# Optimization experiments

Measured on AMD Instinct MI355X. Metric: run time of the kernel, lower is better.

## Reference

```python
"""Hybrid interleaved decoder trunk: DEPTH layers alternating two token mixers.

Even layers: differential attention (Diff-Transformer) with ALiBi, headwise RMSNorm
and a Mamba-style SiLU gate path. Odd layers: chunked causal spatial-gating MLP
(gMLP SGU over 128-position chunks, 8 channel groups) with a Mamba-style SiLU gate
path. Each layer: x += mixer(rmsnorm(x)); x += sigmoid(x W_g) * (p[i] W_p).
Final RMSNorm.

Inputs: x (BATCH, SEQ, D_MODEL) f32, p (DEPTH, BATCH, SEQ, 256) f32, weights.
Output: (BATCH, SEQ, D_MODEL).
"""
import math
import jax, jax.numpy as jnp
from jax import lax
import numpy as np

D_MODEL = 1024
BATCH = 8
SEQ = 4096
DEPTH = 4

N_MIXERS = 2
ATTN_HEADS = 8
ATTN_HEAD_DIM = D_MODEL // (2 * ATTN_HEADS)
ATTN_V_DIM = 2 * ATTN_HEAD_DIM
ATTN_WIDTH = ATTN_HEADS * ATTN_V_DIM
ATTN_IN = 4 * ATTN_WIDTH
Q_BLOCK = 128
LAMBDA_STD = 0.1
SGU_EXPAND = 2
SGU_WIDTH = SGU_EXPAND * D_MODEL
SGU_GROUPS = 8
SGU_GROUP_DIM = SGU_WIDTH // SGU_GROUPS
SGU_IN = 3 * SGU_WIDTH
CHUNK = 128
PLE_DIM = 256

N_ATTN_LAYERS = (DEPTH + 1) // 2
N_SGU_LAYERS = DEPTH // 2
NORM_EPS = 1e-6
SUBLN_EPS = 1e-5
LN_EPS = 1e-5


def rms_norm(x, g, eps=NORM_EPS):
    xf = x.astype(jnp.float32)
    y = xf * lax.rsqrt(jnp.mean(xf * xf, axis=-1, keepdims=True) + eps)
    return (y * g.astype(jnp.float32)).astype(x.dtype)


def layer_norm(x, g, b, eps=LN_EPS):
    xf = x.astype(jnp.float32)
    mu = jnp.mean(xf, axis=-1, keepdims=True)
    xc = xf - mu
    var = jnp.mean(xc * xc, axis=-1, keepdims=True)
    y = xc * lax.rsqrt(var + eps) * g.astype(jnp.float32) + b.astype(jnp.float32)
    return y.astype(x.dtype)


def alibi_slopes(n_heads):
    return jnp.asarray(2.0 ** (-8.0 * np.arange(1, n_heads + 1) / n_heads), dtype=jnp.float32)


def diff_attention_mixer(h, w_in, lam_q1, lam_k1, lam_q2, lam_k2, subln_g, w_out, lambda_init):
    B, S, _ = h.shape
    H, dh, dv = ATTN_HEADS, ATTN_HEAD_DIM, ATTN_V_DIM
    z = h @ w_in
    q, k, v, gate = jnp.split(z, 4, axis=-1)
    q = q.reshape(B, S, H, 2, dh)
    k = k.reshape(B, S, H, 2, dh)
    q1, q2 = q[..., 0, :], q[..., 1, :]
    k1, k2 = k[..., 0, :], k[..., 1, :]
    v = v.reshape(B, S, H, dv)
    f32 = jnp.float32
    lam = (jnp.exp(jnp.sum(lam_q1.astype(f32) * lam_k1.astype(f32)))
           - jnp.exp(jnp.sum(lam_q2.astype(f32) * lam_k2.astype(f32))) + lambda_init)
    slopes = alibi_slopes(H)
    scale = dh ** -0.5
    key_pos = jnp.arange(S)
    n_blocks = S // Q_BLOCK

    def block(i):
        start = i * Q_BLOCK
        qb1 = lax.dynamic_slice_in_dim(q1, start, Q_BLOCK, axis=1)
        qb2 = lax.dynamic_slice_in_dim(q2, start, Q_BLOCK, axis=1)
        qpos = start + jnp.arange(Q_BLOCK)
        dist = (qpos[:, None] - key_pos[None, :]).astype(f32)
        causal = dist >= 0
        bias = -slopes[:, None, None] * dist[None]

        def probs(qb, kk):
            s = jnp.einsum('bqhd,bkhd->bhqk', qb, kk).astype(f32) * scale + bias
            s = jnp.where(causal, s, -jnp.inf)
            return jax.nn.softmax(s, axis=-1)

        a = probs(qb1, k1) - lam * probs(qb2, k2)
        return jnp.einsum('bhqk,bkhd->bqhd', a.astype(v.dtype), v)

    o = lax.map(block, jnp.arange(n_blocks))
    o = jnp.moveaxis(o, 0, 1).reshape(B, S, H, dv)
    o = rms_norm(o, subln_g, SUBLN_EPS) * (1.0 - lambda_init)
    o = o.reshape(B, S, ATTN_WIDTH) * jax.nn.silu(gate)
    return o @ w_out


def sgu_mixer(h, w_in, ln_g, ln_b, w_s, b_s, w_out):
    B, S, _ = h.shape
    z = h @ w_in
    uv = jax.nn.gelu(z[..., :2 * SGU_WIDTH], approximate=False)
    gate = z[..., 2 * SGU_WIDTH:]
    u, v = jnp.split(uv, 2, axis=-1)
    v = layer_norm(v, ln_g, ln_b)
    v = v.reshape(B, S // CHUNK, CHUNK, SGU_GROUPS, SGU_GROUP_DIM)
    causal = jnp.tril(jnp.ones((CHUNK, CHUNK), dtype=w_s.dtype))
    mixed = (jnp.einsum('gts,bcsgd->bctgd', w_s * causal, v)
             + b_s.T[:, :, None])
    y = u * mixed.reshape(B, S, SGU_WIDTH) * jax.nn.silu(gate)
    return y @ w_out


def setup_inputs(seed: int = 0) -> dict:
    key = jax.random.key(seed)
    ks = jax.random.split(key, 24)
    nrm = jax.random.normal
    D = D_MODEL
    na, ns = N_ATTN_LAYERS, N_SGU_LAYERS
    return {
        "x": nrm(ks[0], (BATCH, SEQ, D), jnp.float32),
        "p": nrm(ks[1], (DEPTH, BATCH, SEQ, PLE_DIM), jnp.float32),
        "attn_norm": 1.0 + 0.02 * nrm(ks[2], (na, D), jnp.float32),
        "attn_w_in": nrm(ks[3], (na, D, ATTN_IN), jnp.float32) * D ** -0.5,
        "attn_lam_q1": LAMBDA_STD * nrm(ks[4], (na, ATTN_HEAD_DIM), jnp.float32),
        "attn_lam_k1": LAMBDA_STD * nrm(ks[5], (na, ATTN_HEAD_DIM), jnp.float32),
        "attn_lam_q2": LAMBDA_STD * nrm(ks[6], (na, ATTN_HEAD_DIM), jnp.float32),
        "attn_lam_k2": LAMBDA_STD * nrm(ks[7], (na, ATTN_HEAD_DIM), jnp.float32),
        "attn_subln": 1.0 + 0.02 * nrm(ks[8], (na, ATTN_V_DIM), jnp.float32),
        "attn_w_out": nrm(ks[9], (na, ATTN_WIDTH, D), jnp.float32) * ATTN_WIDTH ** -0.5,
        "sgu_norm": 1.0 + 0.02 * nrm(ks[10], (ns, D), jnp.float32),
        "sgu_w_in": nrm(ks[11], (ns, D, SGU_IN), jnp.float32) * D ** -0.5,
        "sgu_ln_g": 1.0 + 0.02 * nrm(ks[12], (ns, SGU_WIDTH), jnp.float32),
        "sgu_ln_b": 0.02 * nrm(ks[13], (ns, SGU_WIDTH), jnp.float32),
        "sgu_w_s": nrm(ks[14], (ns, SGU_GROUPS, CHUNK, CHUNK), jnp.float32) * CHUNK ** -0.5,
        "sgu_b_s": 1.0 + 0.02 * nrm(ks[15], (ns, SGU_GROUPS, CHUNK), jnp.float32),
        "sgu_w_out": nrm(ks[16], (ns, SGU_WIDTH, D), jnp.float32) * SGU_WIDTH ** -0.5,
        "ple_proj": nrm(ks[17], (DEPTH, PLE_DIM, D), jnp.float32) * PLE_DIM ** -0.5,
        "ple_gate": nrm(ks[18], (DEPTH, D, D), jnp.float32) * D ** -0.5,
        "final_norm": 1.0 + 0.02 * nrm(ks[19], (D,), jnp.float32),
    }


def reference(x, p, attn_norm, attn_w_in, attn_lam_q1, attn_lam_k1, attn_lam_q2, attn_lam_k2,
              attn_subln, attn_w_out, sgu_norm, sgu_w_in, sgu_ln_g, sgu_ln_b, sgu_w_s, sgu_b_s,
              sgu_w_out, ple_proj, ple_gate, final_norm):
    for i in range(DEPTH):
        j = i // N_MIXERS
        if i % N_MIXERS == 0:
            lambda_init = 0.8 - 0.6 * math.exp(-0.3 * i)
            h = rms_norm(x, attn_norm[j])
            x = x + diff_attention_mixer(h, attn_w_in[j], attn_lam_q1[j], attn_lam_k1[j],
                                         attn_lam_q2[j], attn_lam_k2[j], attn_subln[j],
                                         attn_w_out[j], lambda_init)
        else:
            h = rms_norm(x, sgu_norm[j])
            x = x + sgu_mixer(h, sgu_w_in[j], sgu_ln_g[j], sgu_ln_b[j], sgu_w_s[j],
                              sgu_b_s[j], sgu_w_out[j])
        x = x + (p[i] @ ple_proj[i]) * jax.nn.sigmoid(x @ ple_gate[i])
    return rms_norm(x, final_norm)
```

## Files before the change

### kernel.hip

```cpp
#include <hip/hip_runtime.h>
#include <hip/hip_cooperative_groups.h>
#include <cstdio>
#include <cstdint>
namespace cg = cooperative_groups;

#define DI __device__ __forceinline__
typedef unsigned short bf16_t;
typedef short bf16x8 __attribute__((ext_vector_type(8)));
typedef short s16x4 __attribute__((ext_vector_type(4)));
typedef float f32x2 __attribute__((ext_vector_type(2)));
typedef float f32x4 __attribute__((ext_vector_type(4)));
typedef float f32x16 __attribute__((ext_vector_type(16)));
typedef __bf16 bf16x2v __attribute__((ext_vector_type(2)));
typedef unsigned u32x2 __attribute__((ext_vector_type(2)));
typedef unsigned u32x4 __attribute__((ext_vector_type(4)));

constexpr int T_ = 32768, S_ = 4096;
constexpr size_t MiB = 1024 * 1024;
constexpr size_t OFF_XB = 0, OFF_BIG = 64 * MiB, OFF_WIN = 448 * MiB, OFF_WOA = 460 * MiB, OFF_WOS = 464 * MiB, OFF_WP = 472 * MiB,
                 OFF_WG = 474 * MiB, OFF_PB = 482 * MiB, OFF_SS = 498 * MiB, OFF_VST = OFF_SS + 512 * 1024, OFF_WSB = OFF_VST + 2 * MiB;
constexpr int LDS_BYTES = 128 * 1024;
#define LOG2E 1.4426950408889634f

struct Params {
    const float *x, *p, *attn_norm, *attn_w_in, *lq1, *lk1, *lq2, *lk2, *subln, *attn_w_out, *sgu_norm, *sgu_w_in, *ln_g, *ln_b, *w_s, *b_s,
        *sgu_w_out, *ple_proj, *ple_gate, *final_norm;
    float* out;
    char* ws;
    float lam_init0, lam_init2;
};

DI int otid() { int t = threadIdx.x; asm volatile("" : "+v"(t)); return t; }
DI unsigned pk2(float a, float b) { f32x2 v = {a, b}; return __builtin_bit_cast(unsigned, __builtin_convertvector(v, bf16x2v)); }
DI bf16_t f2bf(float a) { return (bf16_t)(pk2(a, 0.f) & 0xffffu); }
DI float bflo(unsigned u) { return __uint_as_float(u << 16); }
DI float bfhi(unsigned u) { return __uint_as_float(u & 0xffff0000u); }
DI float sigmoidf_(float x) { return __builtin_amdgcn_rcpf(1.f + __builtin_amdgcn_exp2f(-x * LOG2E)); }
DI float siluf_(float x) { return x * sigmoidf_(x); }
DI f32x2 gelu_pk(f32x2 v) {
    const f32x2 av = __builtin_elementwise_abs(v), d = av * 0.2316418882f + 1.0f;
    f32x2 t; t.x = __builtin_amdgcn_rcpf(d.x); t.y = __builtin_amdgcn_rcpf(d.y);
    f32x2 q = t * 0.5307027145f + (-0.7265760135f); q = q * t + 0.7107068705f; q = q * t + (-0.142248368f); q = q * t + 0.127414796f; q = q * t;
    const f32x2 s = (v * v) * (-0.72134752044f);
    f32x2 e; e.x = __builtin_amdgcn_exp2f(s.x); e.y = __builtin_amdgcn_exp2f(s.y);
    const f32x2 m = v * (q * e), r = v - m;
    f32x2 o; o.x = v.x < 0.f ? m.x : r.x; o.y = v.y < 0.f ? m.y : r.y; return o;
}
DI int fxr(int row) { return ((row & 3) << 2) | ((row >> 2) & 3); }

DI void conv_T(const float* src, int K, int N, bf16_t* dst, const float* gain, int nscale, float cs, char* ldsc) {
    float* lds = (float*)ldsc;
    const int tilesN = N / 64, ntile = (K / 64) * tilesN;
    for (int ti = blockIdx.x; ti < ntile; ti += gridDim.x) {
        const int tk = ti / tilesN, tn = ti % tilesN; const int tx = otid();
        __syncthreads();
#pragma unroll
        for (int i = 0; i < 8; ++i) {
            const int e = tx + i * 512, kk = e >> 6, nn = e & 63;
            float v = src[(size_t)(tk * 64 + kk) * N + tn * 64 + nn];
            if (gain) v *= gain[tk * 64 + kk];
            if (tn * 64 + nn < nscale) v *= cs;
            lds[kk * 65 + nn] = v;
        }
        __syncthreads();
#pragma unroll
        for (int i = 0; i < 8; ++i) {
            const int e = tx + i * 512, nn = e >> 6, kk = e & 63;
            dst[(size_t)(tn * 64 + nn) * K + tk * 64 + kk] = f2bf(lds[kk * 65 + nn]);
        }
    }
}
DI void conv_flat(const float* src, bf16_t* dst, size_t n) {
    const size_t nch = n / 8;
    const int tx = otid();
    for (size_t c = (size_t)blockIdx.x * 512 + tx; c < nch; c += (size_t)gridDim.x * 512) {
        const f32x4 a = *(const f32x4*)(src + c * 8), b = *(const f32x4*)(src + c * 8 + 4);
        u32x4 w; w.x = pk2(a[0], a[1]); w.y = pk2(a[2], a[3]); w.z = pk2(b[0], b[1]); w.w = pk2(b[2], b[3]);
        *(u32x4*)(dst + c * 8) = w;
    }
}

template <class Epi>
DI void gemm_tile(const bf16_t* A, int lda, const bf16_t* Bt, int ldb, int K, int pm, int pn, char* lds, const Epi& epi) {
    int tid_ = threadIdx.x; asm volatile("" : "+v"(tid_));
    const int tid = tid_, wid = tid >> 6, lane = tid & 63, wr = wid >> 2, wc = wid & 3, fr = lane & 15, fq = lane >> 4;
    f32x4 acc[2][2][4][2];
#pragma unroll
    for (int a = 0; a < 2; ++a)
#pragma unroll
        for (int b = 0; b < 2; ++b)
#pragma unroll
            for (int m = 0; m < 4; ++m)
#pragma unroll
                for (int n = 0; n < 2; ++n) acc[a][b][m][n] = (f32x4){0.f, 0.f, 0.f, 0.f};
    const bf16_t* Ab = A + (size_t)pm * 256 * lda;
    const bf16_t* Bb = Bt + (size_t)pn * 256 * ldb;
    char* sA = lds; char* sB = lds + 32768;
    const int nt = K / 64;
#pragma unroll 1
    for (int kt = 0; kt < nt; ++kt) {
        __syncthreads();
#pragma unroll
        for (int i = 0; i < 4; ++i) {
            const int c = tid + i * 512, r = c >> 3, ch = c & 7;
            const u32x4 va = *(const u32x4*)(Ab + (size_t)r * lda + kt * 64 + ch * 8);
            const u32x4 vb = *(const u32x4*)(Bb + (size_t)r * ldb + kt * 64 + ch * 8);
            *(u32x4*)(sA + r * 128 + ((ch ^ (r & 7)) << 4)) = va;
            *(u32x4*)(sB + r * 128 + ((ch ^ (r & 7)) << 4)) = vb;
        }
        __syncthreads();
#pragma unroll
        for (int ai = 0; ai < 2; ++ai) {
            bf16x8 At[4][2];
#pragma unroll
            for (int m = 0; m < 4; ++m)
#pragma unroll
                for (int k = 0; k < 2; ++k) { const int row = ai * 128 + wr * 64 + m * 16 + fr, ch = k * 4 + fq; At[m][k] = *(const bf16x8*)(sA + row * 128 + ((ch ^ (row & 7)) << 4)); }
#pragma unroll
            for (int bj = 0; bj < 2; ++bj) {
                bf16x8 Bf[2][2];
#pragma unroll
                for (int n = 0; n < 2; ++n)
#pragma unroll
                    for (int k = 0; k < 2; ++k) { const int row = bj * 128 + wc * 32 + n * 16 + fr, ch = k * 4 + fq; Bf[n][k] = *(const bf16x8*)(sB + row * 128 + ((ch ^ (row & 7)) << 4)); }
#pragma unroll
                for (int m = 0; m < 4; ++m)
#pragma unroll
                    for (int n = 0; n < 2; ++n)
#pragma unroll
                        for (int k = 0; k < 2; ++k) acc[ai][bj][m][n] = __builtin_amdgcn_mfma_f32_16x16x32_bf16(Bf[n][k], At[m][k], acc[ai][bj][m][n], 0, 0, 0);
            }
        }
    }
    epi(acc, pm, pn, wr, wc, fr, fq, lds);
}

#define EPI_ARGS const f32x4 (&acc)[2][2][4][2], int pm, int pn, int wr, int wc, int fr, int fq, char* lds
#define ROW_OF(ai, m) (pm * 256 + (ai) * 128 + wr * 64 + (m) * 16 + fr)
#define COL_OF(bj, n) (pn * 256 + (bj) * 128 + wc * 32 + (n) * 16 + fq * 4)
DI float rs_from_ss(const float* ss, int row) { const f32x4 s = *(const f32x4*)(ss + (size_t)row * 4); return rsqrtf((s[0] + s[1] + s[2] + s[3]) * (1.f / 1024.f) + 1e-6f); }
DI void st_bf4(bf16_t* p, f32x4 v) { u32x2 w; w.x = pk2(v[0], v[1]); w.y = pk2(v[2], v[3]); *(u32x2*)p = w; }

template <int NV, class Sink>
DI void tile_row_reduce(float (&vals)[8][NV], int wr, int wc, int fr, int fq, char* lds, Sink sink) {
#pragma unroll
    for (int i = 0; i < 8; ++i)
#pragma unroll
        for (int q = 0; q < NV; ++q) { float v = vals[i][q]; v += __shfl_xor(v, 16); v += __shfl_xor(v, 32); vals[i][q] = v; }
    float* red = (float*)lds;
    __syncthreads();
    if (fq == 0) {
#pragma unroll
        for (int i = 0; i < 8; ++i) { const int R = (i >> 2) * 128 + wr * 64 + (i & 3) * 16 + fr;
#pragma unroll
            for (int q = 0; q < NV; ++q) red[(wc * 256 + R) * NV + q] = vals[i][q]; }
    }
    __syncthreads();
    const int tx = otid();
    if (tx < 256) {
        const int R = tx; float o[NV];
#pragma unroll
        for (int q = 0; q < NV; ++q) o[q] = red[(0 * 256 + R) * NV + q] + red[(1 * 256 + R) * NV + q] + red[(2 * 256 + R) * NV + q] + red[(3 * 256 + R) * NV + q];
        sink(R, o);
    }
}

struct EpiQKVG {
    bf16_t* out; const float* ss;
    DI void operator()(EPI_ARGS) const {
#pragma unroll
        for (int ai = 0; ai < 2; ++ai)
#pragma unroll
            for (int m = 0; m < 4; ++m) { const int row = ROW_OF(ai, m); const float rs = rs_from_ss(ss, row);
#pragma unroll
                for (int bj = 0; bj < 2; ++bj)
#pragma unroll
                    for (int n = 0; n < 2; ++n) st_bf4(out + (size_t)row * 4096 + COL_OF(bj, n), acc[ai][bj][m][n] * rs); }
    }
};
struct EpiSguIn {
    bf16_t* z; const float* ss; float* vst;
    DI void operator()(EPI_ARGS) const {
        const bool do_gelu = pn < 16, do_stats = (pn >= 8) && (pn < 16);
        float vals[8][2];
#pragma unroll
        for (int ai = 0; ai < 2; ++ai)
#pragma unroll
            for (int m = 0; m < 4; ++m) { const int row = ROW_OF(ai, m); const float rs = rs_from_ss(ss, row); float s1 = 0.f, s2 = 0.f;
#pragma unroll
                for (int bj = 0; bj < 2; ++bj)
#pragma unroll
                    for (int n = 0; n < 2; ++n) { f32x4 v = acc[ai][bj][m][n] * rs;
                        if (do_gelu) { const f32x2 a = gelu_pk((f32x2){v[0], v[1]}), b = gelu_pk((f32x2){v[2], v[3]}); v = (f32x4){a.x, a.y, b.x, b.y}; }
                        s1 += (v[0] + v[1]) + (v[2] + v[3]); s2 += (v[0] * v[0] + v[1] * v[1]) + (v[2] * v[2] + v[3] * v[3]);
                        st_bf4(z + (size_t)row * 6144 + COL_OF(bj, n), v); }
                vals[ai * 4 + m][0] = s1; vals[ai * 4 + m][1] = s2; }
        if (do_stats) {
            float* vp = vst; const int pmm = pm, pnn = pn;
            tile_row_reduce<2>(vals, wr, wc, fr, fq, lds, [=](int R, const float (&o)[2]) { float* d = vp + (size_t)(pmm * 256 + R) * 16 + (pnn - 8) * 2; d[0] = o[0]; d[1] = o[1]; });
        }
    }
};
struct EpiRes {
    const float* xin; float* xr; bf16_t* xb; int ldxb;
    DI void operator()(EPI_ARGS) const {
#pragma unroll
        for (int ai = 0; ai < 2; ++ai)
#pragma unroll
            for (int m = 0; m < 4; ++m) { const int row = ROW_OF(ai, m);
#pragma unroll
                for (int bj = 0; bj < 2; ++bj)
#pragma unroll
                    for (int n = 0; n < 2; ++n) { const int col = COL_OF(bj, n); const f32x4 v = *(const f32x4*)(xin + (size_t)row * 1024 + col) + acc[ai][bj][m][n];
                        *(f32x4*)(xr + (size_t)row * 1024 + col) = v; st_bf4(xb + (size_t)row * ldxb + col, v); } }
    }
};
struct EpiE {
    bf16_t* e; int lde;
    DI void operator()(EPI_ARGS) const {
#pragma unroll
        for (int ai = 0; ai < 2; ++ai)
#pragma unroll
            for (int m = 0; m < 4; ++m) { const int row = ROW_OF(ai, m);
#pragma unroll
                for (int bj = 0; bj < 2; ++bj)
#pragma unroll
                    for (int n = 0; n < 2; ++n) st_bf4(e + (size_t)row * lde + COL_OF(bj, n), acc[ai][bj][m][n]); }
    }
};
struct EpiGate {
    float* xr; const bf16_t* e; int lde; bf16_t* xb; float* ss;
    DI void operator()(EPI_ARGS) const {
        float vals[8][1];
#pragma unroll
        for (int ai = 0; ai < 2; ++ai)
#pragma unroll
            for (int m = 0; m < 4; ++m) { const int row = ROW_OF(ai, m); float s2 = 0.f;
#pragma unroll
                for (int bj = 0; bj < 2; ++bj)
#pragma unroll
                    for (int n = 0; n < 2; ++n) { const int col = COL_OF(bj, n);
                        const f32x4 xm = *(const f32x4*)(xr + (size_t)row * 1024 + col); const u32x2 ew = *(const u32x2*)(e + (size_t)row * lde + col);
                        const f32x4 g = acc[ai][bj][m][n]; f32x4 v;
                        v[0] = xm[0] + bflo(ew.x) * sigmoidf_(g[0]); v[1] = xm[1] + bfhi(ew.x) * sigmoidf_(g[1]);
                        v[2] = xm[2] + bflo(ew.y) * sigmoidf_(g[2]); v[3] = xm[3] + bfhi(ew.y) * sigmoidf_(g[3]);
                        s2 += (v[0] * v[0] + v[1] * v[1]) + (v[2] * v[2] + v[3] * v[3]);
                        *(f32x4*)(xr + (size_t)row * 1024 + col) = v; st_bf4(xb + (size_t)row * 1024 + col, v); }
                vals[ai * 4 + m][0] = s2; }
        float* sp = ss; const int pmm = pm, pnn = pn;
        tile_row_reduce<1>(vals, wr, wc, fr, fq, lds, [=](int R, const float (&o)[1]) { sp[(size_t)(pmm * 256 + R) * 4 + pnn] = o[0]; });
    }
};

template <class Epi>
DI void gemm_phase(const bf16_t* A, int lda, const bf16_t* Bt, int ldb, int K, int nM, int nN, char* lds, const Epi& epi, int ubase, int utotal) {
    for (int u = blockIdx.x; u < utotal; u += gridDim.x) {
        const int v = u - ubase; if (v < 0 || v >= nM * nN) continue;
        gemm_tile(A, lda, Bt, ldb, K, v / nN, v % nN, lds, epi);
    }
}

DI void attn_unit(bf16_t* big, int b, int h, int qb, float lam, float slope2, const float* subln_g, float oscale, char* lds) {
    int tid_ = threadIdx.x; asm volatile("" : "+v"(tid_));
    const int tid = tid_, wid = tid >> 6, lane = tid & 63, w = wid & 3, j = wid >> 2, hf = lane >> 5, l32 = lane & 31;
    const int q0 = qb * 128;
    const size_t rowbase = (size_t)b * S_;
    const float NEG_INF = -__builtin_inff();
    bf16x8 qf[4];
    { const bf16_t* Qp = big + (rowbase + q0 + 32 * w + l32) * 4096 + h * 128 + j * 64;
#pragma unroll
      for (int ks = 0; ks < 4; ++ks) qf[ks] = *(const bf16x8*)(Qp + 16 * ks + 8 * hf); }
    f32x16 o[4];
#pragma unroll
    for (int mo = 0; mo < 4; ++mo)
#pragma unroll
        for (int r = 0; r < 16; ++r) o[mo][r] = 0.f;
    float m_run = NEG_INF, l_run = 0.f;
    const int nkt = 2 * qb + 2;
    const bf16_t* Kg = big + rowbase * 4096 + 1024 + h * 128;
    const bf16_t* Vg = big + rowbase * 4096 + 2048 + h * 128;
    u32x4 rg[4];
    auto load_tile = [&](int kt) {
        const size_t key = (size_t)kt * 64 + (tid >> 3);
        rg[0] = *(const u32x4*)(Kg + key * 4096 + (tid & 7) * 8);
        rg[1] = *(const u32x4*)(Kg + key * 4096 + 64 + (tid & 7) * 8);
#pragma unroll
        for (int i = 0; i < 2; ++i) { const int c = tid + 512 * i; const size_t k2 = (size_t)kt * 64 + (c >> 4); rg[2 + i] = *(const u32x4*)(Vg + k2 * 4096 + (c & 15) * 8); }
    };
    auto store_tile = [&](char* buf) {
        { const int row = tid >> 3, ch = tid & 7; const int o_ = row * 128 + ((ch ^ (row & 7)) << 4);
          *(u32x4*)(buf + o_) = rg[0]; *(u32x4*)(buf + 8192 + o_) = rg[1]; }
#pragma unroll
        for (int i = 0; i < 2; ++i) { const int c = tid + 512 * i, row = c >> 4, ch = c & 15; *(u32x4*)(buf + 16384 + row * 256 + ((ch ^ fxr(row)) << 4)) = rg[2 + i]; }
// ... 79 lines not shown
#pragma unroll
        for (int mo = 0; mo < 4; ++mo)
#pragma unroll
            for (int r = 0; r < 16; ++r) ex[(w * 64 + mo * 16 + r) * 64 + lane] = o[mo][r] * inv;
    }
    __syncthreads();
    if (j == 0) {
        float sq = 0.f;
#pragma unroll
        for (int mo = 0; mo < 4; ++mo)
#pragma unroll
            for (int r = 0; r < 16; ++r) { const float v = o[mo][r] * inv - ex[(w * 64 + mo * 16 + r) * 64 + lane]; o[mo][r] = v; sq += v * v; }
        sq += __shfl_xor(sq, 32);
        const float rn = rsqrtf(sq * (1.f / 128.f) + 1e-5f) * oscale;
        bf16_t* rowp = big + (rowbase + q0 + 32 * w + l32) * 4096 + h * 128;
#pragma unroll
        for (int mo = 0; mo < 4; ++mo)
#pragma unroll
            for (int rq = 0; rq < 4; ++rq) { const int dv = 32 * mo + 8 * rq + 4 * hf;
                const u32x2 gw = *(const u32x2*)(rowp + 3072 + dv); const f32x4 sg = *(const f32x4*)(subln_g + dv);
                f32x4 v;
                v[0] = o[mo][4 * rq + 0] * rn * sg[0] * siluf_(bflo(gw.x)); v[1] = o[mo][4 * rq + 1] * rn * sg[1] * siluf_(bfhi(gw.x));
                v[2] = o[mo][4 * rq + 2] * rn * sg[2] * siluf_(bflo(gw.y)); v[3] = o[mo][4 * rq + 3] * rn * sg[3] * siluf_(bfhi(gw.y));
                st_bf4(rowp + dv, v); }
    }
}

DI void sgu_unit(bf16_t* z, int chunk, int g, const bf16_t* wsb, const float* bs, const float* lng, const float* lnb, const float* vst, char* lds) {
    int tid_ = threadIdx.x; asm volatile("" : "+v"(tid_));
    const int tid = tid_, wid = tid >> 6, lane = tid & 63, tt = wid & 3, dh = wid >> 2, hf = lane >> 5, l32 = lane & 31;
    const int t0 = chunk * 128;
    float* stt = (float*)(lds + 65536);
    __syncthreads();
    if (tid < 128) { const float* pv = vst + (size_t)(t0 + tid) * 16; float s1 = 0.f, s2 = 0.f;
#pragma unroll
        for (int i = 0; i < 8; ++i) { s1 += pv[2 * i]; s2 += pv[2 * i + 1]; }
        const float mu = s1 * (1.f / 2048.f), var = s2 * (1.f / 2048.f) - mu * mu;
        stt[2 * tid] = mu; stt[2 * tid + 1] = rsqrtf(fmaxf(var, 0.f) + 1e-5f); }
    const int nks = 2 * (tt + 1);
    bf16x8 wf[8];
#pragma unroll
    for (int ks = 0; ks < 8; ++ks) { if (ks < nks) wf[ks] = *(const bf16x8*)(wsb + ((size_t)g * 128 + 32 * tt + l32) * 128 + 16 * ks + 8 * hf); else wf[ks] = (bf16x8){0, 0, 0, 0, 0, 0, 0, 0}; }
    const int ch = tid & 31;
    float gq[8], bq[8];
    { const f32x4 a = *(const f32x4*)(lng + g * 256 + ch * 8), b = *(const f32x4*)(lng + g * 256 + ch * 8 + 4), c = *(const f32x4*)(lnb + g * 256 + ch * 8), d = *(const f32x4*)(lnb + g * 256 + ch * 8 + 4);
#pragma unroll
      for (int i = 0; i < 4; ++i) { gq[i] = a[i]; gq[4 + i] = b[i]; bq[i] = c[i]; bq[4 + i] = d[i]; } }
    __syncthreads();
#pragma unroll
    for (int i = 0; i < 8; ++i) { const int row = (tid >> 5) + 16 * i;
        const u32x4 raw = *(const u32x4*)(z + (size_t)(t0 + row) * 6144 + 2048 + g * 256 + ch * 8);
        const float mu = stt[2 * row], rstd = stt[2 * row + 1];
        float f[8]; f[0] = bflo(raw.x); f[1] = bfhi(raw.x); f[2] = bflo(raw.y); f[3] = bfhi(raw.y); f[4] = bflo(raw.z); f[5] = bfhi(raw.z); f[6] = bflo(raw.w); f[7] = bfhi(raw.w);
#pragma unroll
        for (int e = 0; e < 8; ++e) f[e] = (f[e] - mu) * rstd * gq[e] + bq[e];
        u32x4 w4; w4.x = pk2(f[0], f[1]); w4.y = pk2(f[2], f[3]); w4.z = pk2(f[4], f[5]); w4.w = pk2(f[6], f[7]);
        *(u32x4*)(lds + row * 512 + ((ch ^ fxr(row)) << 4)) = w4; }
    __syncthreads();
    f32x16 acc[4];
#pragma unroll
    for (int mo = 0; mo < 4; ++mo)
#pragma unroll
        for (int r = 0; r < 16; ++r) acc[mo][r] = 0.f;
    const int g_blk = (lane >> 4) & 1, g_q = (lane & 15) >> 2, g_p = lane & 3;
#pragma unroll
    for (int ks = 0; ks < 8; ++ks) {
        if (ks < nks) {
#pragma unroll
            for (int mo = 0; mo < 4; ++mo) {
                const int row0 = 16 * ks + 8 * hf + g_q, row1 = row0 + 4, chx = 4 * (dh * 4 + mo) + 2 * g_blk + (g_p >> 1);
                const s16x4 lo = __builtin_amdgcn_ds_read_tr16_b64_v4i16((__attribute__((address_space(3))) s16x4*)(lds + row0 * 512 + ((chx ^ fxr(row0)) << 4) + 8 * (g_p & 1)));
                const s16x4 hi = __builtin_amdgcn_ds_read_tr16_b64_v4i16((__attribute__((address_space(3))) s16x4*)(lds + row1 * 512 + ((chx ^ fxr(row1)) << 4) + 8 * (g_p & 1)));
                const bf16x8 vf = {lo[0], lo[1], lo[2], lo[3], hi[0], hi[1], hi[2], hi[3]};
                acc[mo] = __builtin_amdgcn_mfma_f32_32x32x16_bf16(vf, wf[ks], acc[mo], 0, 0, 0);
            }
        }
    }
    const float bsv = bs[g * 128 + 32 * tt + l32];
    bf16_t* rowp = z + (size_t)(t0 + 32 * tt + l32) * 6144 + g * 256;
#pragma unroll
    for (int mo = 0; mo < 4; ++mo)
#pragma unroll
        for (int rq = 0; rq < 4; ++rq) { const int d = (dh * 4 + mo) * 32 + 8 * rq + 4 * hf;
            const u32x2 uw = *(const u32x2*)(rowp + d), gw = *(const u32x2*)(rowp + 4096 + d);
            f32x4 v;
            v[0] = bflo(uw.x) * (acc[mo][4 * rq + 0] + bsv) * siluf_(bflo(gw.x)); v[1] = bfhi(uw.x) * (acc[mo][4 * rq + 1] + bsv) * siluf_(bfhi(gw.x));
            v[2] = bflo(uw.y) * (acc[mo][4 * rq + 2] + bsv) * siluf_(bflo(gw.y)); v[3] = bfhi(uw.y) * (acc[mo][4 * rq + 3] + bsv) * siluf_(bfhi(gw.y));
            st_bf4(rowp + d, v); }
}

DI float wave_sum(float v) {
#pragma unroll
    for (int o = 32; o > 0; o >>= 1) v += __shfl_xor(v, o);
    return v;
}

__global__ __launch_bounds__(512) void mega_fwd(Params P) {
    extern __shared__ __attribute__((aligned(16))) char lds[];
    cg::grid_group grid = cg::this_grid();
    char* ws = P.ws;
    bf16_t* XB = (bf16_t*)(ws + OFF_XB); bf16_t* BIG = (bf16_t*)(ws + OFF_BIG); bf16_t* WIN = (bf16_t*)(ws + OFF_WIN);
    bf16_t* WOA = (bf16_t*)(ws + OFF_WOA); bf16_t* WOS = (bf16_t*)(ws + OFF_WOS); bf16_t* WP = (bf16_t*)(ws + OFF_WP); bf16_t* WG = (bf16_t*)(ws + OFF_WG);
    bf16_t* PB = (bf16_t*)(ws + OFF_PB); float* SS = (float*)(ws + OFF_SS); float* VST = (float*)(ws + OFF_VST); bf16_t* WSB = (bf16_t*)(ws + OFF_WSB);
    float* XR = P.out;
    const int G = gridDim.x;

    for (int jl = 0; jl < 2; ++jl) {
        conv_T(P.attn_w_out + (size_t)jl * 1024 * 1024, 1024, 1024, WOA + (size_t)jl * 1024 * 1024, nullptr, 0, 1.f, lds);
        conv_T(P.sgu_w_out + (size_t)jl * 2048 * 1024, 2048, 1024, WOS + (size_t)jl * 1024 * 2048, nullptr, 0, 1.f, lds);
    }
    for (int i = 0; i < 4; ++i) {
        conv_T(P.ple_proj + (size_t)i * 256 * 1024, 256, 1024, WP + (size_t)i * 1024 * 256, nullptr, 0, 1.f, lds);
        conv_T(P.ple_gate + (size_t)i * 1024 * 1024, 1024, 1024, WG + (size_t)i * 1024 * 1024, nullptr, 0, 1.f, lds);
    }
    conv_T(P.attn_w_in, 1024, 4096, WIN, P.attn_norm, 1024, 0.125f * LOG2E, lds);
    { const int tid = otid();
    for (size_t e = (size_t)blockIdx.x * 512 + tid; e < (size_t)2 * 8 * 128 * 128; e += (size_t)G * 512) {
        const int s = (int)(e & 127), t = (int)((e >> 7) & 127);
        WSB[e] = (s <= t) ? f2bf(P.w_s[e]) : (bf16_t)0;
    } }
    { const int tid = otid(), wid = tid >> 6, lane = tid & 63;
    for (int row = blockIdx.x * 8 + wid; row < T_; row += G * 8) {
        const float* xr = P.x + (size_t)row * 1024; float sq = 0.f;
#pragma unroll
        for (int i = 0; i < 4; ++i) { const f32x4 v = *(const f32x4*)(xr + i * 256 + lane * 4); sq += (v[0] * v[0] + v[1] * v[1]) + (v[2] * v[2] + v[3] * v[3]);
            st_bf4(XB + (size_t)row * 1024 + i * 256 + lane * 4, v); }
        sq = wave_sum(sq);
        if (lane == 0) *(f32x4*)(SS + (size_t)row * 4) = (f32x4){sq, 0.f, 0.f, 0.f};
    } }
    grid.sync();

    for (int layer = 0; layer < 4; ++layer) {
        const int jl = layer >> 1;
        const bool is_attn = (layer & 1) == 0;
        const float* xin = (layer == 0) ? P.x : XR;
        conv_flat(P.p + (size_t)layer * T_ * 256, PB, (size_t)T_ * 256);
        if (is_attn) {
            { EpiQKVG epi{BIG, SS}; gemm_phase(XB, 1024, WIN, 1024, 1024, 128, 16, lds, epi, 0, 2048); }
            grid.sync();
            {
                float lam; const int lane = otid() & 63;
                { const float a = (lane < 64) ? P.lq1[jl * 64 + lane] * P.lk1[jl * 64 + lane] : 0.f, b2 = P.lq2[jl * 64 + lane] * P.lk2[jl * 64 + lane];
                  lam = __expf(wave_sum(a)) - __expf(wave_sum(b2)) + (layer == 0 ? P.lam_init0 : P.lam_init2); }
                const float oscale = 1.f - (layer == 0 ? P.lam_init0 : P.lam_init2);
                const int xcd = blockIdx.x & 7, slot = blockIdx.x >> 3;
                if (G == 256) {
                    for (int i = 0; i < 4; ++i) {
                        const int bh = i * 16 + xcd * 2 + (slot >> 4), pq = slot & 15;
                        const int b = bh >> 3, h = bh & 7;
                        const float slope2 = exp2f(-(float)(h + 1)) * LOG2E;
                        attn_unit(BIG, b, h, 31 - pq, lam, slope2, P.subln + jl * 128, oscale, lds);
                        attn_unit(BIG, b, h, pq, lam, slope2, P.subln + jl * 128, oscale, lds);
                    }
                } else {
                    for (int u = blockIdx.x; u < 2048; u += G) {
                        const int bh = u >> 5, qb = 31 - (u & 31); const int b = bh >> 3, h = bh & 7;
                        const float slope2 = exp2f(-(float)(h + 1)) * LOG2E;
                        attn_unit(BIG, b, h, qb, lam, slope2, P.subln + jl * 128, oscale, lds);
                    }
                }
            }
            grid.sync();
            { EpiRes epi{xin, XR, BIG + 2048, 4096}; gemm_phase(BIG, 4096, WOA + (size_t)jl * 1024 * 1024, 1024, 1024, 128, 4, lds, epi, 0, 1024); }
            { EpiE epi{BIG + 1024, 4096}; gemm_phase(PB, 256, WP + (size_t)layer * 1024 * 256, 256, 256, 128, 4, lds, epi, 512, 1024); }
            grid.sync();
            if (layer + 1 < 4) conv_T(P.sgu_w_in + (size_t)jl * 1024 * 6144, 1024, 6144, WIN, P.sgu_norm + jl * 1024, 0, 1.f, lds);
            { EpiGate epi{XR, BIG + 1024, 4096, XB, SS}; gemm_phase(BIG + 2048, 4096, WG + (size_t)layer * 1024 * 1024, 1024, 1024, 128, 4, lds, epi, 0, 512); }
            grid.sync();
        } else {
            { EpiSguIn epi{BIG, SS, VST}; gemm_phase(XB, 1024, WIN, 1024, 1024, 128, 24, lds, epi, 0, 3072); }
            grid.sync();
            for (int u = blockIdx.x; u < 2048; u += G) {
                sgu_unit(BIG, u >> 3, u & 7, WSB + (size_t)jl * 8 * 128 * 128, P.b_s + jl * 8 * 128, P.ln_g + jl * 2048, P.ln_b + jl * 2048, VST, lds);
            }
            grid.sync();
            { EpiRes epi{xin, XR, BIG + 4096, 6144}; gemm_phase(BIG, 6144, WOS + (size_t)jl * 1024 * 2048, 2048, 2048, 128, 4, lds, epi, 0, 1024); }
            { EpiE epi{BIG + 2048, 6144}; gemm_phase(PB, 256, WP + (size_t)layer * 1024 * 256, 256, 256, 128, 4, lds, epi, 512, 1024); }
            grid.sync();
            if (layer + 1 < 4) conv_T(P.attn_w_in + (size_t)(jl + 1) * 1024 * 4096, 1024, 4096, WIN, P.attn_norm + (jl + 1) * 1024, 1024, 0.125f * LOG2E, lds);
            { EpiGate epi{XR, BIG + 2048, 6144, XB, SS}; gemm_phase(BIG + 4096, 6144, WG + (size_t)layer * 1024 * 1024, 1024, 1024, 128, 4, lds, epi, 0, 512); }
            grid.sync();
        }
    }
    const int tid = otid(), wid = tid >> 6, lane = tid & 63;
    for (int row = blockIdx.x * 8 + wid; row < T_; row += G * 8) {
        const float rs = rs_from_ss(SS, row);
        float* xr = XR + (size_t)row * 1024;
#pragma unroll
        for (int i = 0; i < 4; ++i) { const int c = i * 256 + lane * 4; const f32x4 v = *(const f32x4*)(xr + c), gg = *(const f32x4*)(P.final_norm + c);
            *(f32x4*)(xr + c) = v * rs * gg; }
    }
}

extern "C" void kernel_launch(void* const* d_in, const int* in_sizes, int n_in, void* d_out, int out_size, void* d_ws, size_t ws_size, hipStream_t stream) {
    static int grid_blocks = 0;
    if (!grid_blocks) {
        int dev = 0, cus = 0, per_cu = 0;
        hipGetDevice(&dev);
        hipDeviceGetAttribute(&cus, hipDeviceAttributeMultiprocessorCount, dev);
        hipFuncSetAttribute((const void*)mega_fwd, hipFuncAttributeMaxDynamicSharedMemorySize, LDS_BYTES);
        hipOccupancyMaxActiveBlocksPerMultiprocessor(&per_cu, mega_fwd, 512, LDS_BYTES);
        if (per_cu < 1) per_cu = 1;
        grid_blocks = cus * 1;
    }
    Params P{};
    const float** pp = (const float**)&P;
    for (int i = 0; i < 20; ++i) pp[i] = (const float*)d_in[i];
    P.out = (float*)d_out; P.ws = (char*)d_ws;
    P.lam_init0 = 0.2f; P.lam_init2 = (float)(0.8 - 0.6 * 0.54881163609402643);
    void* args[] = {&P};
    hipError_t e = hipLaunchCooperativeKernel((void*)mega_fwd, dim3(grid_blocks), dim3(512), args, LDS_BYTES, stream);
    if (e != hipSuccess) fprintf(stderr, "cooperative launch failed: %s (grid %d)\n", hipGetErrorString(e), grid_blocks);
}
```

Measured before the change: 6.669 ms.

## Pipeline GEMM phases with async global-to-LDS loads and persistent tile scheduling

Replaces the synchronous per-tile GEMM (global load, LDS store, then compute) with a persistent gemm_phase. It double-buffers A/B half-tiles in LDS through global_load_lds, interleaves MFMA bursts with the next loads, and prefetches the following tile's first k-steps during the last iteration. Tiles are ordered per XCD in grouped order for L2 reuse. Epilogue row reductions drop the LDS cross-wave reduce and instead write per-wave partial sums to widened SS/VST buffers, which readers then sum. This trades a more fragile hand-scheduled barrier/waitcnt pipeline and larger stats buffers for better overlap of memory and compute. Concurrent gemm_phase calls (EpiRes and EpiE) now both span the full grid rather than being split by unit range.

```diff
diff --git a/kernel.hip b/kernel.hip
--- a/kernel.hip
+++ b/kernel.hip
@@ -18,7 +18,7 @@
 constexpr int T_ = 32768, S_ = 4096;
 constexpr size_t MiB = 1024 * 1024;
 constexpr size_t OFF_XB = 0, OFF_BIG = 64 * MiB, OFF_WIN = 448 * MiB, OFF_WOA = 460 * MiB, OFF_WOS = 464 * MiB, OFF_WP = 472 * MiB,
-                 OFF_WG = 474 * MiB, OFF_PB = 482 * MiB, OFF_SS = 498 * MiB, OFF_VST = OFF_SS + 512 * 1024, OFF_WSB = OFF_VST + 2 * MiB;
+                 OFF_WG = 474 * MiB, OFF_PB = 482 * MiB, OFF_SS = 498 * MiB, OFF_VST = 500 * MiB, OFF_WSB = 508 * MiB;
 constexpr int LDS_BYTES = 128 * 1024;
 #define LOG2E 1.4426950408889634f
 
@@ -80,10 +80,51 @@
     }
 }
 
+typedef __attribute__((address_space(3))) unsigned char lds_uc;
+constexpr int HTB = 128 * 64 * 2;
+DI int lds_byte(int r, int c) { const int st = (r >> 4) * 2 + (c >> 5), rr = r & 15, cc = c & 31, ob = rr * 64 + cc * 2; return st * 1024 + (ob ^ (((ob >> 9) & 1) << 5)); }
+DI void stage_rc(int b, int& R, int& C) { const int st = b / 1024, sb = b % 1024, swz = sb ^ (((sb >> 9) & 1) << 5); R = (st >> 1) * 16 + swz / 64; C = (st & 1) * 32 + (swz % 64) / 2; }
+struct Unit { int pm, pn; };
+struct StaticOrder {
+    int nM, nN, nwg, G, c;
+    DI void init(int M, int N, int G_, int c_) { nM = M / 256; nN = N / 256; nwg = nM * nN; G = G_; c = c_; }
+    DI bool next(int i, Unit& u) const {
+        const long L = (long)i * G + c; if (L >= nwg) return false;
+        int wgid = (int)L; { const int q = nwg / 8, r = nwg % 8, xcd = wgid % 8, off = wgid / 8; wgid = (xcd < r ? xcd * (q + 1) : r * (q + 1) + (xcd - r) * q) + off; }
+        const int nig = 8 * nN, gid = wgid / nig, fm = gid * 8, gsz = (nM - fm) < 8 ? (nM - fm) : 8;
+        u.pm = fm + ((wgid % nig) % gsz); u.pn = (wgid % nig) / gsz; return true;
+    }
+};
+
 template <class Epi>
-DI void gemm_tile(const bf16_t* A, int lda, const bf16_t* Bt, int ldb, int K, int pm, int pn, char* lds, const Epi& epi) {
-    int tid_ = threadIdx.x; asm volatile("" : "+v"(tid_));
-    const int tid = tid_, wid = tid >> 6, lane = tid & 63, wr = wid >> 2, wc = wid & 3, fr = lane & 15, fq = lane >> 4;
+DI void gemm_phase(char* lds_generic, const bf16_t* A, int lda, const bf16_t* Bt, int ldb, int K, int M, int N, const Epi& E) {
+    lds_uc* lds = (lds_uc*)lds_generic;
+    const int tid = otid(), wid = __builtin_amdgcn_readfirstlane(tid >> 6), lane = tid & 63, wr = wid >> 2, wc = wid & 3, fr = lane & 15, fq = lane >> 4;
+    StaticOrder S; S.init(M, N, gridDim.x, blockIdx.x);
+    const int nt = K / 64;
+    unsigned voffA[2], voffB[2];
+#pragma unroll
+    for (int i = 0; i < 2; ++i) { int R, C; stage_rc(tid * 16 + i * 8192, R, C); voffA[i] = (unsigned)(R * lda + C) * 2u; voffB[i] = (unsigned)(R * ldb + C) * 2u; }
+    const size_t kstep = 128;
+    const size_t hstepA = (size_t)128 * lda * 2, hstepB = (size_t)128 * ldb * 2, tstepA = 2 * hstepA, tstepB = 2 * hstepB;
+    const unsigned ldsw = (unsigned)wid * 1024u;
+    const int aoff = lds_byte(wr * 64 + fr, fq * 8), boff = lds_byte(wc * 32 + fr, fq * 8);
+#define PG8_SA(b, h) (((b) * 2 + (h)) * HTB)
+#define PG8_SB(b, h) ((4 + (b) * 2 + (h)) * HTB)
+#define PG8_STAGE(bufoff, gbase, voff) do { _Pragma("unroll") for (int _i = 0; _i < 2; ++_i) \
+        __builtin_amdgcn_global_load_lds((const unsigned*)((const char*)(gbase) + (voff)[_i]), (__attribute__((address_space(3))) unsigned*)(lds + (bufoff) + ldsw + _i * 8192), 16, 0, 0); } while (0)
+#define PG8_LDA(dst, b, h) do { _Pragma("unroll") for (int m = 0; m < 4; ++m) _Pragma("unroll") for (int k = 0; k < 2; ++k) dst[m][k] = *(const __attribute__((address_space(3))) bf16x8*)(lds + PG8_SA(b, h) + aoff + m * 2048 + k * 1024); } while (0)
+#define PG8_LDB(dst, b, h) do { _Pragma("unroll") for (int n = 0; n < 2; ++n) _Pragma("unroll") for (int k = 0; k < 2; ++k) dst[n][k] = *(const __attribute__((address_space(3))) bf16x8*)(lds + PG8_SB(b, h) + boff + n * 2048 + k * 1024); } while (0)
+#define PG8_MMA(ai, bj, At, Bt_) do { __builtin_amdgcn_s_setprio(1); _Pragma("unroll") for (int m = 0; m < 4; ++m) _Pragma("unroll") for (int n = 0; n < 2; ++n) _Pragma("unroll") for (int k = 0; k < 2; ++k) \
+        acc[ai][bj][m][n] = __builtin_amdgcn_mfma_f32_16x16x32_bf16(Bt_[n][k], At[m][k], acc[ai][bj][m][n], 0, 0, 0); __builtin_amdgcn_s_setprio(0); } while (0)
+#define PG8_WAIT_V(n) asm volatile("s_waitcnt vmcnt(" #n ")" ::: "memory")
+#define PG8_WAIT_L(n) asm volatile("s_waitcnt lgkmcnt(" #n ")" ::: "memory")
+#define PG8_BAR __builtin_amdgcn_s_barrier()
+#define PG8_SCHED __builtin_amdgcn_sched_barrier(0)
+    Unit cur, nxt; int ui = 0;
+    __syncthreads();
+    if (!S.next(0, cur)) return;
+    PG8_WAIT_V(0);
     f32x4 acc[2][2][4][2];
 #pragma unroll
     for (int a = 0; a < 2; ++a)
@@ -93,77 +134,64 @@
             for (int m = 0; m < 4; ++m)
 #pragma unroll
                 for (int n = 0; n < 2; ++n) acc[a][b][m][n] = (f32x4){0.f, 0.f, 0.f, 0.f};
-    const bf16_t* Ab = A + (size_t)pm * 256 * lda;
-    const bf16_t* Bb = Bt + (size_t)pn * 256 * ldb;
-    char* sA = lds; char* sB = lds + 32768;
-    const int nt = K / 64;
+    bf16x8 At[4][2], B0[2][2], B1[2][2];
+    const char* cA = (const char*)A + (size_t)cur.pm * tstepA; const char* cB = (const char*)Bt + (size_t)cur.pn * tstepB;
+    PG8_STAGE(PG8_SB(0, 0), cB, voffB); PG8_STAGE(PG8_SA(0, 0), cA, voffA); PG8_STAGE(PG8_SB(0, 1), cB + hstepB, voffB); PG8_STAGE(PG8_SA(0, 1), cA + hstepA, voffA);
+    if (wr == 1) PG8_BAR;
+    PG8_WAIT_V(4); PG8_BAR;
+    PG8_STAGE(PG8_SB(1, 0), cB + kstep, voffB); PG8_STAGE(PG8_SA(1, 0), cA + kstep, voffA); PG8_STAGE(PG8_SB(1, 1), cB + hstepB + kstep, voffB);
+    PG8_WAIT_V(6); PG8_BAR;
+    for (;;) {
+        const bool has_next = S.next(ui + 1, nxt);
+        const char* nA = has_next ? (const char*)A + (size_t)nxt.pm * tstepA : cA; const char* nB = has_next ? (const char*)Bt + (size_t)nxt.pn * tstepB : cB;
 #pragma unroll 1
-    for (int kt = 0; kt < nt; ++kt) {
-        __syncthreads();
-#pragma unroll
-        for (int i = 0; i < 4; ++i) {
-            const int c = tid + i * 512, r = c >> 3, ch = c & 7;
-            const u32x4 va = *(const u32x4*)(Ab + (size_t)r * lda + kt * 64 + ch * 8);
-            const u32x4 vb = *(const u32x4*)(Bb + (size_t)r * ldb + kt * 64 + ch * 8);
-            *(u32x4*)(sA + r * 128 + ((ch ^ (r & 7)) << 4)) = va;
-            *(u32x4*)(sB + r * 128 + ((ch ^ (r & 7)) << 4)) = vb;
+        for (int t = 0; t < nt; t += 2) {
+            const bool last = (t == nt - 2);
+            const char* a1 = cA + (size_t)(t + 1) * kstep;
+            const char* a2 = last ? nA : cA + (size_t)(t + 2) * kstep; const char* b2 = last ? nB : cB + (size_t)(t + 2) * kstep;
+            const char* a3 = a2 + kstep; const char* b3 = b2 + kstep;
+            PG8_LDB(B0, 0, 0); PG8_SCHED; PG8_LDA(At, 0, 0); PG8_STAGE(PG8_SA(1, 1), a1 + hstepA, voffA);
+            PG8_WAIT_L(8); PG8_BAR; PG8_WAIT_L(0); PG8_MMA(0, 0, At, B0); PG8_BAR; PG8_SCHED;
+            PG8_LDB(B1, 0, 1); PG8_STAGE(PG8_SB(0, 0), b2, voffB);
+            PG8_BAR; PG8_WAIT_L(0); PG8_MMA(0, 1, At, B1); PG8_BAR;
+            PG8_LDA(At, 0, 1); PG8_STAGE(PG8_SA(0, 0), a2, voffA);
+            PG8_BAR; PG8_WAIT_L(0); PG8_MMA(1, 0, At, B0); PG8_BAR; PG8_SCHED;
+            PG8_STAGE(PG8_SB(0, 1), b2 + hstepB, voffB);
+            PG8_WAIT_V(6); PG8_BAR; PG8_MMA(1, 1, At, B1); PG8_BAR;
+            PG8_LDB(B0, 1, 0); PG8_SCHED; PG8_LDA(At, 1, 0); PG8_STAGE(PG8_SA(0, 1), a2 + hstepA, voffA);
+            PG8_WAIT_L(8); PG8_BAR; PG8_WAIT_L(0); PG8_MMA(0, 0, At, B0); PG8_BAR; PG8_SCHED;
+            PG8_LDB(B1, 1, 1); PG8_STAGE(PG8_SB(1, 0), b3, voffB);
+            PG8_BAR; PG8_WAIT_L(0); PG8_MMA(0, 1, At, B1); PG8_BAR;
+            PG8_LDA(At, 1, 1); PG8_STAGE(PG8_SA(1, 0), a3, voffA);
+            PG8_BAR; PG8_WAIT_L(0); PG8_MMA(1, 0, At, B0); PG8_BAR; PG8_SCHED;
+            PG8_STAGE(PG8_SB(1, 1), b3 + hstepB, voffB);
+            PG8_WAIT_V(6); PG8_BAR; PG8_MMA(1, 1, At, B1); PG8_BAR;
         }
-        __syncthreads();
-#pragma unroll
-        for (int ai = 0; ai < 2; ++ai) {
-            bf16x8 At[4][2];
-#pragma unroll
-            for (int m = 0; m < 4; ++m)
-#pragma unroll
-                for (int k = 0; k < 2; ++k) { const int row = ai * 128 + wr * 64 + m * 16 + fr, ch = k * 4 + fq; At[m][k] = *(const bf16x8*)(sA + row * 128 + ((ch ^ (row & 7)) << 4)); }
-#pragma unroll
-            for (int bj = 0; bj < 2; ++bj) {
-                bf16x8 Bf[2][2];
-#pragma unroll
-                for (int n = 0; n < 2; ++n)
-#pragma unroll
-                    for (int k = 0; k < 2; ++k) { const int row = bj * 128 + wc * 32 + n * 16 + fr, ch = k * 4 + fq; Bf[n][k] = *(const bf16x8*)(sB + row * 128 + ((ch ^ (row & 7)) << 4)); }
+        E(acc, cur.pm, cur.pn, wr, wc, fr, fq);
+        if (!has_next) break;
+#pragma unroll
+        for (int a = 0; a < 2; ++a)
+#pragma unroll
+            for (int b = 0; b < 2; ++b)
 #pragma unroll
                 for (int m = 0; m < 4; ++m)
 #pragma unroll
-                    for (int n = 0; n < 2; ++n)
-#pragma unroll
-                        for (int k = 0; k < 2; ++k) acc[ai][bj][m][n] = __builtin_amdgcn_mfma_f32_16x16x32_bf16(Bf[n][k], At[m][k], acc[ai][bj][m][n], 0, 0, 0);
-            }
-        }
-    }
-    epi(acc, pm, pn, wr, wc, fr, fq, lds);
-}
-
-#define EPI_ARGS const f32x4 (&acc)[2][2][4][2], int pm, int pn, int wr, int wc, int fr, int fq, char* lds
+                    for (int n = 0; n < 2; ++n) acc[a][b][m][n] = (f32x4){0.f, 0.f, 0.f, 0.f};
+        cur = nxt; cA = nA; cB = nB; ++ui;
+    }
+    PG8_WAIT_V(0);
+    if (wr == 0) PG8_BAR;
+    PG8_BAR;
+}
+
+#define EPI_ARGS const f32x4 (&acc)[2][2][4][2], int pm, int pn, int wr, int wc, int fr, int fq
 #define ROW_OF(ai, m) (pm * 256 + (ai) * 128 + wr * 64 + (m) * 16 + fr)
 #define COL_OF(bj, n) (pn * 256 + (bj) * 128 + wc * 32 + (n) * 16 + fq * 4)
-DI float rs_from_ss(const float* ss, int row) { const f32x4 s = *(const f32x4*)(ss + (size_t)row * 4); return rsqrtf((s[0] + s[1] + s[2] + s[3]) * (1.f / 1024.f) + 1e-6f); }
+DI float rs_from_ss(const float* ss, int row) {
+    const f32x4* p = (const f32x4*)(ss + (size_t)row * 16); const f32x4 s = (p[0] + p[1]) + (p[2] + p[3]);
+    return rsqrtf(((s[0] + s[1]) + (s[2] + s[3])) * (1.f / 1024.f) + 1e-6f); }
 DI void st_bf4(bf16_t* p, f32x4 v) { u32x2 w; w.x = pk2(v[0], v[1]); w.y = pk2(v[2], v[3]); *(u32x2*)p = w; }
-
-template <int NV, class Sink>
-DI void tile_row_reduce(float (&vals)[8][NV], int wr, int wc, int fr, int fq, char* lds, Sink sink) {
-#pragma unroll
-    for (int i = 0; i < 8; ++i)
-#pragma unroll
-        for (int q = 0; q < NV; ++q) { float v = vals[i][q]; v += __shfl_xor(v, 16); v += __shfl_xor(v, 32); vals[i][q] = v; }
-    float* red = (float*)lds;
-    __syncthreads();
-    if (fq == 0) {
-#pragma unroll
-        for (int i = 0; i < 8; ++i) { const int R = (i >> 2) * 128 + wr * 64 + (i & 3) * 16 + fr;
-#pragma unroll
-            for (int q = 0; q < NV; ++q) red[(wc * 256 + R) * NV + q] = vals[i][q]; }
-    }
-    __syncthreads();
-    const int tx = otid();
-    if (tx < 256) {
-        const int R = tx; float o[NV];
-#pragma unroll
-        for (int q = 0; q < NV; ++q) o[q] = red[(0 * 256 + R) * NV + q] + red[(1 * 256 + R) * NV + q] + red[(2 * 256 + R) * NV + q] + red[(3 * 256 + R) * NV + q];
-        sink(R, o);
-    }
-}
+DI float quad_sum(float v) { v += __shfl_xor(v, 16); v += __shfl_xor(v, 32); return v; }
 
 struct EpiQKVG {
     bf16_t* out; const float* ss;
@@ -182,7 +210,6 @@
     bf16_t* z; const float* ss; float* vst;
     DI void operator()(EPI_ARGS) const {
         const bool do_gelu = pn < 16, do_stats = (pn >= 8) && (pn < 16);
-        float vals[8][2];
 #pragma unroll
         for (int ai = 0; ai < 2; ++ai)
 #pragma unroll
@@ -194,11 +221,8 @@
                         if (do_gelu) { const f32x2 a = gelu_pk((f32x2){v[0], v[1]}), b = gelu_pk((f32x2){v[2], v[3]}); v = (f32x4){a.x, a.y, b.x, b.y}; }
                         s1 += (v[0] + v[1]) + (v[2] + v[3]); s2 += (v[0] * v[0] + v[1] * v[1]) + (v[2] * v[2] + v[3] * v[3]);
                         st_bf4(z + (size_t)row * 6144 + COL_OF(bj, n), v); }
-                vals[ai * 4 + m][0] = s1; vals[ai * 4 + m][1] = s2; }
-        if (do_stats) {
-            float* vp = vst; const int pmm = pm, pnn = pn;
-            tile_row_reduce<2>(vals, wr, wc, fr, fq, lds, [=](int R, const float (&o)[2]) { float* d = vp + (size_t)(pmm * 256 + R) * 16 + (pnn - 8) * 2; d[0] = o[0]; d[1] = o[1]; });
-        }
+                if (do_stats) { s1 = quad_sum(s1); s2 = quad_sum(s2);
+                    if (fq == 0) *(f32x2*)(vst + ((size_t)row * 32 + (pn - 8) * 4 + wc) * 2) = (f32x2){s1, s2}; } }
     }
 };
 struct EpiRes {
@@ -231,7 +255,6 @@
 struct EpiGate {
     float* xr; const bf16_t* e; int lde; bf16_t* xb; float* ss;
     DI void operator()(EPI_ARGS) const {
-        float vals[8][1];
 #pragma unroll
         for (int ai = 0; ai < 2; ++ai)
 #pragma unroll
@@ -246,19 +269,10 @@
                         v[2] = xm[2] + bflo(ew.y) * sigmoidf_(g[2]); v[3] = xm[3] + bfhi(ew.y) * sigmoidf_(g[3]);
                         s2 += (v[0] * v[0] + v[1] * v[1]) + (v[2] * v[2] + v[3] * v[3]);
                         *(f32x4*)(xr + (size_t)row * 1024 + col) = v; st_bf4(xb + (size_t)row * 1024 + col, v); }
-                vals[ai * 4 + m][0] = s2; }
-        float* sp = ss; const int pmm = pm, pnn = pn;
-        tile_row_reduce<1>(vals, wr, wc, fr, fq, lds, [=](int R, const float (&o)[1]) { sp[(size_t)(pmm * 256 + R) * 4 + pnn] = o[0]; });
+                s2 = quad_sum(s2);
+                if (fq == 0) ss[(size_t)row * 16 + pn * 4 + wc] = s2; }
     }
 };
-
-template <class Epi>
-DI void gemm_phase(const bf16_t* A, int lda, const bf16_t* Bt, int ldb, int K, int nM, int nN, char* lds, const Epi& epi, int ubase, int utotal) {
-    for (int u = blockIdx.x; u < utotal; u += gridDim.x) {
-        const int v = u - ubase; if (v < 0 || v >= nM * nN) continue;
-        gemm_tile(A, lda, Bt, ldb, K, v / nN, v % nN, lds, epi);
-    }
-}
 
 DI void attn_unit(bf16_t* big, int b, int h, int qb, float lam, float slope2, const float* subln_g, float oscale, char* lds) {
     int tid_ = threadIdx.x; asm volatile("" : "+v"(tid_));
@@ -404,9 +418,9 @@
     const int t0 = chunk * 128;
     float* stt = (float*)(lds + 65536);
     __syncthreads();
-    if (tid < 128) { const float* pv = vst + (size_t)(t0 + tid) * 16; float s1 = 0.f, s2 = 0.f;
-#pragma unroll
-        for (int i = 0; i < 8; ++i) { s1 += pv[2 * i]; s2 += pv[2 * i + 1]; }
+    if (tid < 128) { const f32x4* pv = (const f32x4*)(vst + (size_t)(t0 + tid) * 64); float s1 = 0.f, s2 = 0.f;
+#pragma unroll
+        for (int i = 0; i < 16; ++i) { const f32x4 q4 = pv[i]; s1 += q4[0] + q4[2]; s2 += q4[1] + q4[3]; }
         const float mu = s1 * (1.f / 2048.f), var = s2 * (1.f / 2048.f) - mu * mu;
         stt[2 * tid] = mu; stt[2 * tid + 1] = rsqrtf(fmaxf(var, 0.f) + 1e-5f); }
     const int nks = 2 * (tt + 1);
@@ -470,12 +484,15 @@
 __global__ __launch_bounds__(512) void mega_fwd(Params P) {
     extern __shared__ __attribute__((aligned(16))) char lds[];
     cg::grid_group grid = cg::this_grid();
-    char* ws = P.ws;
-    bf16_t* XB = (bf16_t*)(ws + OFF_XB); bf16_t* BIG = (bf16_t*)(ws + OFF_BIG); bf16_t* WIN = (bf16_t*)(ws + OFF_WIN);
-    bf16_t* WOA = (bf16_t*)(ws + OFF_WOA); bf16_t* WOS = (bf16_t*)(ws + OFF_WOS); bf16_t* WP = (bf16_t*)(ws + OFF_WP); bf16_t* WG = (bf16_t*)(ws + OFF_WG);
-    bf16_t* PB = (bf16_t*)(ws + OFF_PB); float* SS = (float*)(ws + OFF_SS); float* VST = (float*)(ws + OFF_VST); bf16_t* WSB = (bf16_t*)(ws + OFF_WSB);
+#define WS_PTRS char* ws = P.ws; asm volatile("" : "+s"(ws)); \
+    bf16_t* XB = (bf16_t*)(ws + OFF_XB); bf16_t* BIG = (bf16_t*)(ws + OFF_BIG); bf16_t* WIN = (bf16_t*)(ws + OFF_WIN); \
+    bf16_t* WOA = (bf16_t*)(ws + OFF_WOA); bf16_t* WOS = (bf16_t*)(ws + OFF_WOS); bf16_t* WP = (bf16_t*)(ws + OFF_WP); bf16_t* WG = (bf16_t*)(ws + OFF_WG); \
+    bf16_t* PB = (bf16_t*)(ws + OFF_PB); float* SS = (float*)(ws + OFF_SS); float* VST = (float*)(ws + OFF_VST); bf16_t* WSB = (bf16_t*)(ws + OFF_WSB); \
+    (void)XB; (void)BIG; (void)WIN; (void)WOA; (void)WOS; (void)WP; (void)WG; (void)PB; (void)SS; (void)VST; (void)WSB;
     float* XR = P.out;
     const int G = gridDim.x;
+    {
+    WS_PTRS
 
     for (int jl = 0; jl < 2; ++jl) {
         conv_T(P.attn_w_out + (size_t)jl * 1024 * 1024, 1024, 1024, WOA + (size_t)jl * 1024 * 1024, nullptr, 0, 1.f, lds);
@@ -498,17 +515,20 @@
         for (int i = 0; i < 4; ++i) { const f32x4 v = *(const f32x4*)(xr + i * 256 + lane * 4); sq += (v[0] * v[0] + v[1] * v[1]) + (v[2] * v[2] + v[3] * v[3]);
             st_bf4(XB + (size_t)row * 1024 + i * 256 + lane * 4, v); }
         sq = wave_sum(sq);
-        if (lane == 0) *(f32x4*)(SS + (size_t)row * 4) = (f32x4){sq, 0.f, 0.f, 0.f};
+        if (lane < 16) SS[(size_t)row * 16 + lane] = (lane == 0) ? sq : 0.f;
     } }
+    }
     grid.sync();
 
+#pragma unroll 1
     for (int layer = 0; layer < 4; ++layer) {
+        WS_PTRS
         const int jl = layer >> 1;
         const bool is_attn = (layer & 1) == 0;
         const float* xin = (layer == 0) ? P.x : XR;
         conv_flat(P.p + (size_t)layer * T_ * 256, PB, (size_t)T_ * 256);
         if (is_attn) {
-            { EpiQKVG epi{BIG, SS}; gemm_phase(XB, 1024, WIN, 1024, 1024, 128, 16, lds, epi, 0, 2048); }
+            { EpiQKVG epi{BIG, SS}; gemm_phase(lds, XB, 1024, WIN, 1024, 1024, T_, 4096, epi); }
             grid.sync();
             {
                 float lam; const int lane = otid() & 63;
@@ -533,27 +553,28 @@
                 }
             }
             grid.sync();
-            { EpiRes epi{xin, XR, BIG + 2048, 4096}; gemm_phase(BIG, 4096, WOA + (size_t)jl * 1024 * 1024, 1024, 1024, 128, 4, lds, epi, 0, 1024); }
-            { EpiE epi{BIG + 1024, 4096}; gemm_phase(PB, 256, WP + (size_t)layer * 1024 * 256, 256, 256, 128, 4, lds, epi, 512, 1024); }
+            { EpiRes epi{xin, XR, BIG + 2048, 4096}; gemm_phase(lds, BIG, 4096, WOA + (size_t)jl * 1024 * 1024, 1024, 1024, T_, 1024, epi); }
+            { EpiE epi{BIG + 1024, 4096}; gemm_phase(lds, PB, 256, WP + (size_t)layer * 1024 * 256, 256, 256, T_, 1024, epi); }
             grid.sync();
             if (layer + 1 < 4) conv_T(P.sgu_w_in + (size_t)jl * 1024 * 6144, 1024, 6144, WIN, P.sgu_norm + jl * 1024, 0, 1.f, lds);
-            { EpiGate epi{XR, BIG + 1024, 4096, XB, SS}; gemm_phase(BIG + 2048, 4096, WG + (size_t)layer * 1024 * 1024, 1024, 1024, 128, 4, lds, epi, 0, 512); }
+            { EpiGate epi{XR, BIG + 1024, 4096, XB, SS}; gemm_phase(lds, BIG + 2048, 4096, WG + (size_t)layer * 1024 * 1024, 1024, 1024, T_, 1024, epi); }
             grid.sync();
         } else {
-            { EpiSguIn epi{BIG, SS, VST}; gemm_phase(XB, 1024, WIN, 1024, 1024, 128, 24, lds, epi, 0, 3072); }
+            { EpiSguIn epi{BIG, SS, VST}; gemm_phase(lds, XB, 1024, WIN, 1024, 1024, T_, 6144, epi); }
             grid.sync();
             for (int u = blockIdx.x; u < 2048; u += G) {
                 sgu_unit(BIG, u >> 3, u & 7, WSB + (size_t)jl * 8 * 128 * 128, P.b_s + jl * 8 * 128, P.ln_g + jl * 2048, P.ln_b + jl * 2048, VST, lds);
             }
             grid.sync();
-            { EpiRes epi{xin, XR, BIG + 4096, 6144}; gemm_phase(BIG, 6144, WOS + (size_t)jl * 1024 * 2048, 2048, 2048, 128, 4, lds, epi, 0, 1024); }
-            { EpiE epi{BIG + 2048, 6144}; gemm_phase(PB, 256, WP + (size_t)layer * 1024 * 256, 256, 256, 128, 4, lds, epi, 512, 1024); }
+            { EpiRes epi{xin, XR, BIG + 4096, 6144}; gemm_phase(lds, BIG, 6144, WOS + (size_t)jl * 1024 * 2048, 2048, 2048, T_, 1024, epi); }
+            { EpiE epi{BIG + 2048, 6144}; gemm_phase(lds, PB, 256, WP + (size_t)layer * 1024 * 256, 256, 256, T_, 1024, epi); }
             grid.sync();
             if (layer + 1 < 4) conv_T(P.attn_w_in + (size_t)(jl + 1) * 1024 * 4096, 1024, 4096, WIN, P.attn_norm + (jl + 1) * 1024, 1024, 0.125f * LOG2E, lds);
-            { EpiGate epi{XR, BIG + 2048, 6144, XB, SS}; gemm_phase(BIG + 4096, 6144, WG + (size_t)layer * 1024 * 1024, 1024, 1024, 128, 4, lds, epi, 0, 512); }
+            { EpiGate epi{XR, BIG + 2048, 6144, XB, SS}; gemm_phase(lds, BIG + 4096, 6144, WG + (size_t)layer * 1024 * 1024, 1024, 1024, T_, 1024, epi); }
             grid.sync();
         }
     }
+    WS_PTRS
     const int tid = otid(), wid = tid >> 6, lane = tid & 63;
     for (int row = blockIdx.x * 8 + wid; row < T_; row += G * 8) {
         const float rs = rs_from_ss(SS, row);
```

After: 5.836 ms. 12.5% less time.
